# Performance work log

Hardware: AMD Instinct MI355X
Metric: run time of the kernel (lower is better)

The kernel has to match this reference:

```python
"""Hybrid YOCO-style decoder trunk: stick-breaking attention layer(s) followed by
dilated sliding-window attention layer(s) that all read one shared K/V.

Inputs:  x (BATCH, SEQ, D_MODEL) float32 plus learned parameters.
Output:  (BATCH, SEQ, D_MODEL) float32.
"""
import math
import jax, jax.numpy as jnp
from jax import lax

D_MODEL = 1024
BATCH = 16
SEQ = 2048
DEPTH = 2

N_HEADS = 16
HEAD_DIM = D_MODEL // N_HEADS
N_A_LAYERS = DEPTH // 2
N_B_LAYERS = DEPTH - N_A_LAYERS
Q_BLOCK = 128
DILATED_GROUPS = ((128, 1), (512, 4), (2048, 16))
N_GROUPS = len(DILATED_GROUPS)
NUM_BUCKETS = 32
MAX_DISTANCE = 2048
D_FF = -(-8 * D_MODEL // (3 * 256)) * 256
RMS_EPS = 1e-6
NEG_INF = -1e30


def rms_norm(x, g):
    xf = x.astype(jnp.float32)
    y = xf * lax.rsqrt(jnp.mean(xf * xf, axis=-1, keepdims=True) + RMS_EPS)
    return (y * g.astype(jnp.float32)).astype(x.dtype)


def swiglu(x, w_gate_up, w_down):
    gate, up = jnp.split(x @ w_gate_up, 2, axis=-1)
    return (jax.nn.silu(gate) * up) @ w_down


def stick_breaking_attention(q, k, v):
    """q,k,v: (B,H,S,dh). A[t,s] = beta_ts * prod_{s<j<t}(1-beta_tj), s<t, beta = sigmoid(q.k/sqrt(dh))."""
    b, h, s, dh = q.shape
    nb = s // Q_BLOCK
    scale = dh ** -0.5
    kf = k.astype(jnp.float32)
    vf = v.astype(jnp.float32)
    qb = q.reshape(b, h, nb, Q_BLOCK, dh).transpose(2, 0, 1, 3, 4)
    key_pos = jnp.arange(s)

    def one_block(args):
        q_blk, j = args
        z = jnp.einsum('bhqd,bhkd->bhqk', q_blk.astype(jnp.float32), kf) * scale
        q_pos = j * Q_BLOCK + jnp.arange(Q_BLOCK)
        strict = key_pos[None, :] < q_pos[:, None]
        log_stay = jnp.where(strict, jax.nn.log_sigmoid(-z), 0.0)
        after = jnp.concatenate([log_stay[..., 1:], jnp.zeros_like(log_stay[..., :1])], axis=-1)
        log_a = jax.nn.log_sigmoid(z) + lax.cumsum(after, axis=3, reverse=True)
        a = jnp.where(strict, jnp.exp(log_a), 0.0)
        return jnp.einsum('bhqk,bhkd->bhqd', a, vf)

    out = lax.map(one_block, (qb, jnp.arange(nb)))
    return out.transpose(1, 2, 0, 3, 4).reshape(b, h, s, dh).astype(q.dtype)


def mixer_a(xn, w_qkv, w_o):
    b, s, _ = xn.shape
    qkv = (xn @ w_qkv).reshape(b, s, 3, N_HEADS, HEAD_DIM)
    q = qkv[:, :, 0].transpose(0, 2, 1, 3)
    k = qkv[:, :, 1].transpose(0, 2, 1, 3)
    v = qkv[:, :, 2].transpose(0, 2, 1, 3)
    o = stick_breaking_attention(q, k, v)
    return o.transpose(0, 2, 1, 3).reshape(b, s, D_MODEL) @ w_o


def to_strided_blocks(t, dilation):
    """(B,S,H,dh) -> (B,d,H,nb,BLK,dh): residue class r holds positions r, r+d, r+2d, ..."""
    b, s, h, dh = t.shape
    L = s // dilation
    nb = -(-L // Q_BLOCK)
    t = t.reshape(b, L, dilation, h, dh).transpose(0, 2, 3, 1, 4)
    t = jnp.pad(t, ((0, 0), (0, 0), (0, 0), (0, nb * Q_BLOCK - L), (0, 0)))
    return t.reshape(b, dilation, h, nb, Q_BLOCK, dh)


def banded_keys(kb):
    """(B,d,H,nb,BLK,dh) -> (B,d,H,nb,2*BLK,dh): previous block followed by current block."""
    prev = jnp.concatenate([jnp.zeros_like(kb[:, :, :, :1]), kb[:, :, :, :-1]], axis=3)
    return jnp.concatenate([prev, kb], axis=4)


def from_strided_blocks(t, s):
    """(B,d,H,nb,BLK,...) -> (B,S,H,...)."""
    b, d, h, nb, blk = t.shape[:5]
    rest = t.shape[5:]
    L = s // d
    t = t.reshape((b, d, h, nb * blk) + rest)[:, :, :, :L]
    t = jnp.moveaxis(t, 3, 1)
    return t.reshape((b, s, h) + rest)


def relative_bucket(distance):
    """T5 unidirectional bucketing of non-negative token distance into NUM_BUCKETS."""
    max_exact = NUM_BUCKETS // 2
    n = jnp.maximum(distance, 0)
    large = max_exact + (jnp.log(jnp.maximum(n, 1).astype(jnp.float32) / max_exact)
                         / math.log(MAX_DISTANCE / max_exact)
                         * (NUM_BUCKETS - max_exact)).astype(jnp.int32)
    large = jnp.minimum(large, NUM_BUCKETS - 1)
    return jnp.where(n < max_exact, n, large)


def dilated_group_attention(qb, kk, vv, rel_bias, window, dilation):
    """qb: (B,d,H,nb,BLK,dh); kk,vv: (B,d,H,nb,2BLK,dh). Returns output and log-denominator."""
    nb = qb.shape[3]
    w_sub = window // dilation
    scale = HEAD_DIM ** -0.5
    i = jnp.arange(Q_BLOCK)[:, None]
    m = jnp.arange(2 * Q_BLOCK)[None, :]
    rel = Q_BLOCK + i - m
    band = (rel >= 0) & (rel <= w_sub)
    blk = jnp.arange(nb)[:, None, None]
    valid = band[None] & (blk * Q_BLOCK - Q_BLOCK + m[None] >= 0)
    bias = rel_bias[relative_bucket(rel * dilation)]
    bias = jnp.transpose(bias, (2, 0, 1))[:, None].astype(jnp.float32)
    s = jnp.einsum('brhnqd,brhnkd->brhnqk', qb.astype(jnp.float32), kk.astype(jnp.float32)) * scale + bias
    s = jnp.where(valid, s, NEG_INF)
    lse = jax.nn.logsumexp(s, axis=-1)
    p = jnp.exp(s - lse[..., None])
    o = jnp.einsum('brhnqk,brhnkd->brhnqd', p, vv.astype(jnp.float32))
    return o, lse


def shared_kv_from(x, g_kv, w_kv):
    """One K/V for every B layer: per dilation group, strided-gathered banded keys/values."""
    b, s, _ = x.shape
    kv = (rms_norm(x, g_kv) @ w_kv).reshape(b, s, N_GROUPS, 2, N_HEADS, HEAD_DIM)
    out = []
    for g, (_, dilation) in enumerate(DILATED_GROUPS):
        out.append(banded_keys(to_strided_blocks(kv[:, :, g, 0], dilation)))
        out.append(banded_keys(to_strided_blocks(kv[:, :, g, 1], dilation)))
    return out


def mixer_b(xn, shared_kv, w_q, w_o, rel_bias):
    b, s, _ = xn.shape
    q = (xn @ w_q).reshape(b, s, N_GROUPS, N_HEADS, HEAD_DIM)
    outs, lses = [], []
    for g, (window, dilation) in enumerate(DILATED_GROUPS):
        qb = to_strided_blocks(q[:, :, g], dilation)
        o, lse = dilated_group_attention(qb, shared_kv[2 * g], shared_kv[2 * g + 1], rel_bias, window, dilation)
        outs.append(from_strided_blocks(o, s))
        lses.append(from_strided_blocks(lse, s))
    o = jnp.stack(outs, axis=0)
    lse = jnp.stack(lses, axis=0)
    wts = jax.nn.softmax(lse, axis=0)
    o = jnp.sum(wts[..., None] * o, axis=0)
    return o.reshape(b, s, D_MODEL).astype(xn.dtype) @ w_o


def setup_inputs(seed: int = 0) -> dict:
    key = jax.random.key(seed)
    ks = jax.random.split(key, 12)
    f32 = jnp.float32
    d = D_MODEL
    x = jax.random.normal(ks[0], (BATCH, SEQ, d), f32)
    norm_gains = 1.0 + 0.1 * jax.random.normal(ks[1], (DEPTH, 4, d), f32)
    w_qkv_a = jax.random.normal(ks[2], (N_A_LAYERS, d, 3 * d), f32) * d ** -0.5
    w_o_a = jax.random.normal(ks[3], (N_A_LAYERS, d, d), f32) * d ** -0.5
    g_kv = 1.0 + 0.1 * jax.random.normal(ks[4], (d,), f32)
    w_kv_b = jax.random.normal(ks[5], (d, N_GROUPS * 2 * d), f32) * d ** -0.5
    w_q_b = jax.random.normal(ks[6], (N_B_LAYERS, d, N_GROUPS * d), f32) * d ** -0.5
    w_o_b = jax.random.normal(ks[7], (N_B_LAYERS, d, d), f32) * d ** -0.5
    rel_bias = 0.5 * jax.random.normal(ks[8], (NUM_BUCKETS, N_HEADS), f32)
    w_gate_up = jax.random.normal(ks[9], (DEPTH, d, 2 * D_FF), f32) * d ** -0.5
    w_down = jax.random.normal(ks[10], (DEPTH, D_FF, d), f32) * D_FF ** -0.5
    return {"x": x, "norm_gains": norm_gains, "w_qkv_a": w_qkv_a, "w_o_a": w_o_a,
            "g_kv": g_kv, "w_kv_b": w_kv_b, "w_q_b": w_q_b, "w_o_b": w_o_b,
            "rel_bias": rel_bias, "w_gate_up": w_gate_up, "w_down": w_down}


def reference(x, norm_gains, w_qkv_a, w_o_a, g_kv, w_kv_b, w_q_b, w_o_b, rel_bias, w_gate_up, w_down):
    shared_kv = None
    for layer in range(DEPTH):
        g = norm_gains[layer]
        h = rms_norm(x, g[0])
        if layer < N_A_LAYERS:
            h = mixer_a(h, w_qkv_a[layer], w_o_a[layer])
        else:
            if layer == N_A_LAYERS:
                shared_kv = shared_kv_from(x, g_kv, w_kv_b)
            j = layer - N_A_LAYERS
            h = mixer_b(h, shared_kv, w_q_b[j], w_o_b[j], rel_bias)
        x = x + rms_norm(h, g[1])
        h = swiglu(rms_norm(x, g[2]), w_gate_up[layer], w_down[layer])
        x = x + rms_norm(h, g[3])
    return x
```

## Files before the change

kernel.hip:

```cpp
#include <hip/hip_runtime.h>
#include <hip/hip_cooperative_groups.h>
#include <cstdio>
#include <cstdint>
namespace cg = cooperative_groups;
namespace pg8 {
#define PG8_LAS __attribute__((address_space(3)))
typedef unsigned short bf16_t;
typedef short bf16x8 __attribute__((ext_vector_type(8)));
typedef float f32x4 __attribute__((ext_vector_type(4)));
typedef unsigned u32x4 __attribute__((ext_vector_type(4)));
constexpr int BM = 256, BK = 64, HALF = 128, HTB = HALF * BK * 2  , STAGE_BYTES = 8 * HTB, NXCD = 8, WGM = 8;

__host__ __device__ __forceinline__ int lds_byte(int r, int c) { const int st = (r >> 4) * 2 + (c >> 5), rr = r & 15, cc = c & 31, ob = rr * 64 + cc * 2; return st * 1024 + (ob ^ (((ob >> 9) & 1) << 5)); }
__host__ __device__ __forceinline__ void stage_rc(int b, int& R, int& C) { const int st = b / 1024, sb = b % 1024, swz = sb ^ (((sb >> 9) & 1) << 5); R = (st >> 1) * 16 + swz / 64; C = (st & 1) * 32 + (swz % 64) / 2; }
__host__ __device__ __forceinline__ int perm32(int rho) { const int n = rho >> 4, i = rho & 15; return 8 * (i >> 2) + 4 * n + (i & 3); }

struct Unit { int pm, pn; };
struct Gemm { const bf16_t* A; const bf16_t* Bt; int M, N, K; };

struct StaticOrder {
    int nM, nN, nwg, G, c;
    __host__ __device__ void init(int M, int N, int G_, int c_) { nM = M / BM; nN = N / BM; nwg = nM * nN; G = G_; c = c_; }
    __host__ __device__ bool next(int i, Unit& u) const {
        const long L = (long)i * G + c; if (L >= nwg) return false;
// ... 15 lines not shown
    __device__ __forceinline__ void operator()(const f32x4 (&acc)[2][2][4][2], const Unit& u, int wr, int wc, int fr, int fq) const {
        const int row0 = u.pm * BM + wr * 64 + fr; const int col0 = u.pn * BM + wc * 32 + 8 * fq;
#pragma unroll
        for (int ai = 0; ai < 2; ++ai)
#pragma unroll
            for (int m = 0; m < 4; ++m) { bf16_t* rowp = O + (size_t)(row0 + ai * HALF + m * 16) * ldc + col0;
#pragma unroll
                for (int bj = 0; bj < 2; ++bj) { const f32x4 v0 = acc[ai][bj][m][0], v1 = acc[ai][bj][m][1];
                    u32x4 w; w.x = cvtpk(v0[0], v0[1]); w.y = cvtpk(v0[2], v0[3]); w.z = cvtpk(v1[0], v1[1]); w.w = cvtpk(v1[2], v1[3]);
                    *(u32x4*)(rowp + bj * HALF) = w; } }
    }
};
struct EpiSwiglu {
    static constexpr bool PERM = true, AFTER_DRAIN = false;
    bf16_t* O; int ldc;
    __device__ __forceinline__ float act(float g, float u) const { const float e = __builtin_amdgcn_exp2f(-1.4426950408889634f * g); return g * u * __builtin_amdgcn_rcpf(1.0f + e); }
    __device__ __forceinline__ void operator()(const f32x4 (&acc)[2][2][4][2], const Unit& u, int wr, int wc, int fr, int fq) const {
        const int row0 = u.pm * BM + wr * 64 + fr; const int col0 = u.pn * HALF + wc * 32 + 8 * fq;
#pragma unroll
        for (int ai = 0; ai < 2; ++ai)
#pragma unroll
            for (int m = 0; m < 4; ++m) { bf16_t* rowp = O + (size_t)(row0 + ai * HALF + m * 16) * ldc + col0;
                const f32x4 g0 = acc[ai][0][m][0], g1 = acc[ai][0][m][1], u0 = acc[ai][1][m][0], u1 = acc[ai][1][m][1];
                u32x4 w; w.x = cvtpk(act(g0[0], u0[0]), act(g0[1], u0[1])); w.y = cvtpk(act(g0[2], u0[2]), act(g0[3], u0[3]));
                w.z = cvtpk(act(g1[0], u1[0]), act(g1[1], u1[1])); w.w = cvtpk(act(g1[2], u1[2]), act(g1[3], u1[3]));
                *(u32x4*)rowp = w; }
    }
};

template <class Epi, class Sched, bool ALIGN_EPI = false, bool SP2 = false>
__device__ __forceinline__ void gemm_phase(PG8_LAS unsigned char* lds, const Gemm g, const Sched& S, const Epi& E) {
    const int tid = threadIdx.x, wid = __builtin_amdgcn_readfirstlane(tid >> 6), lane = tid & 63, wr = wid >> 2, wc = wid & 3, fr = lane & 15, fq = lane >> 4;
    const int K = g.K, nt = K / BK;
    unsigned voffA[2], voffB[2];
#pragma unroll
    for (int i = 0; i < 2; ++i) { int R, C; stage_rc(tid * 16 + i * 8192, R, C); const int Rb = Epi::PERM ? ((R & ~31) + perm32(R & 31)) : R;
        voffA[i] = (unsigned)(R * K + C) * 2u; voffB[i] = (unsigned)(Rb * K + C) * 2u; }
    const size_t kstep = (size_t)(BK * 2);
    const size_t hstep = (size_t)HALF * K * 2;
    const size_t tstep = 2 * hstep;
    const unsigned ldsw = (unsigned)wid * 1024u;
    const int aoff = lds_byte(wr * 64 + fr, fq * 8), boff = lds_byte(wc * 32 + fr, fq * 8);
#define PG8_SA(b, h) (((b) * 2 + (h)) * HTB)
#define PG8_SB(b, h) ((4 + (b) * 2 + (h)) * HTB)
#define PG8_STAGE(bufoff, gbase, voff) do { _Pragma("unroll") for (int _i = 0; _i < 2; ++_i) \
        __builtin_amdgcn_global_load_lds((const unsigned*)((const char*)(gbase) + (voff)[_i]), (PG8_LAS unsigned*)(lds + (bufoff) + ldsw + _i * 8192), 16, 0, 0); } while (0)
#define PG8_LDA(dst, b, h) do { _Pragma("unroll") for (int m = 0; m < 4; ++m) _Pragma("unroll") for (int k = 0; k < 2; ++k) dst[m][k] = *(const PG8_LAS bf16x8*)(lds + PG8_SA(b, h) + aoff + m * 2048 + k * 1024); } while (0)
#define PG8_LDB(dst, b, h) do { _Pragma("unroll") for (int n = 0; n < 2; ++n) _Pragma("unroll") for (int k = 0; k < 2; ++k) dst[n][k] = *(const PG8_LAS bf16x8*)(lds + PG8_SB(b, h) + boff + n * 2048 + k * 1024); } while (0)
#define PG8_MMA(ai, bj, At, Bt) do { __builtin_amdgcn_s_setprio(1); _Pragma("unroll") for (int m = 0; m < 4; ++m) _Pragma("unroll") for (int n = 0; n < 2; ++n) _Pragma("unroll") for (int k = 0; k < 2; ++k) \
        acc[ai][bj][m][n] = __builtin_amdgcn_mfma_f32_16x16x32_bf16(Bt[n][k], At[m][k], acc[ai][bj][m][n], 0, 0, 0); __builtin_amdgcn_s_setprio(0); } while (0)
#define PG8_WAIT_V(n) asm volatile("s_waitcnt vmcnt(" #n ")" ::: "memory")
#define PG8_WAIT_L(n) asm volatile("s_waitcnt lgkmcnt(" #n ")" ::: "memory")
#define PG8_BAR __builtin_amdgcn_s_barrier()
#define PG8_SCHED __builtin_amdgcn_sched_barrier(0)
    Unit cur, nxt; int ui = 0;
    if (!S.next(0, cur)) return;
    f32x4 acc[2][2][4][2];
#pragma unroll
    for (int a = 0; a < 2; ++a)
#pragma unroll
        for (int b = 0; b < 2; ++b)
#pragma unroll
            for (int m = 0; m < 4; ++m)
#pragma unroll
                for (int n = 0; n < 2; ++n) acc[a][b][m][n] = (f32x4){0.f, 0.f, 0.f, 0.f};
    bf16x8 At[4][2], B0[2][2], B1[2][2];
    const char* cA = (const char*)g.A + (size_t)cur.pm * tstep; const char* cB = (const char*)g.Bt + (size_t)cur.pn * tstep;
    S.a_ready(cur);
    if constexpr (SP2) {
        PG8_STAGE(PG8_SB(0, 0), cB, voffB); PG8_STAGE(PG8_SB(0, 1), cB + hstep, voffB); PG8_STAGE(PG8_SA(0, 0), cA, voffA); PG8_STAGE(PG8_SA(0, 1), cA + hstep, voffA);
        if (wr == 1) PG8_BAR;
        PG8_WAIT_V(2); PG8_BAR;
        PG8_STAGE(PG8_SB(1, 0), cB + kstep, voffB); PG8_STAGE(PG8_SA(1, 0), cA + kstep, voffA); PG8_STAGE(PG8_SB(1, 1), cB + hstep + kstep, voffB);
        PG8_WAIT_V(6); PG8_BAR;
    } else {
        PG8_STAGE(PG8_SB(0, 0), cB, voffB); PG8_STAGE(PG8_SA(0, 0), cA, voffA); PG8_STAGE(PG8_SB(0, 1), cB + hstep, voffB); PG8_STAGE(PG8_SA(0, 1), cA + hstep, voffA);
        if (wr == 1) PG8_BAR;
        PG8_WAIT_V(4); PG8_BAR;
        PG8_STAGE(PG8_SB(1, 0), cB + kstep, voffB); PG8_STAGE(PG8_SA(1, 0), cA + kstep, voffA); PG8_STAGE(PG8_SB(1, 1), cB + hstep + kstep, voffB);
// ... 52 lines not shown
    }
    PG8_WAIT_V(0);
    if constexpr (!ALIGN_EPI) { if (wr == 0) PG8_BAR; }
    PG8_BAR;
    if constexpr (Epi::AFTER_DRAIN) { E.fused(acc, cur, wr, wc, fr, fq, lds, wid, lane); S.done(cur); }
#undef PG8_SA
#undef PG8_SB
#undef PG8_STAGE
#undef PG8_LDA
#undef PG8_LDB
#undef PG8_MMA
#undef PG8_WAIT_V
#undef PG8_WAIT_L
#undef PG8_BAR
#undef PG8_SCHED
}
}

#define LAS __attribute__((address_space(3)))
typedef pg8::bf16_t bf16_t; typedef pg8::bf16x8 bf16x8; typedef pg8::f32x4 f32x4; typedef pg8::u32x4 u32x4;
typedef float f32x16 __attribute__((ext_vector_type(16)));
typedef unsigned u32x2 __attribute__((ext_vector_type(2)));
typedef short v4i16_t __attribute__((ext_vector_type(4)));
using pg8::cvtpk;

constexpr int BATCH = 16, SEQ = 2048, DM = 1024, NH = 16, HD = 64, DFF = 2816, MROWS = BATCH * SEQ;
constexpr float RMS_EPS = 1e-6f;
constexpr float LOG2E = 1.4426950408889634f;
constexpr float QSCALE = 0.125f * LOG2E;
constexpr size_t MiB = 1u << 20;
constexpr size_t WS_WQKVA = 1 * MiB, WS_WOA = 7 * MiB, WS_WGU0 = 9 * MiB, WS_WD0 = 20 * MiB, WS_WB = 26 * MiB  , WS_WOB = 44 * MiB,
                 WS_WGU1 = 46 * MiB, WS_WD1 = 57 * MiB, WS_BIAS = 63 * MiB, WS_XN = 65 * MiB, WS_QKV = 129 * MiB, WS_ACT = 129 * MiB  ,
                 WS_OB = 321 * MiB, WS_H = 385 * MiB, WS_LSE0 = 449 * MiB, WS_LSE1 = 451 * MiB, WS_END = 453 * MiB;
constexpr int LDS_BYTES = 147456;

struct Params { const float *x, *gains, *w_qkv_a, *w_o_a, *g_kv, *w_kv_b, *w_q_b, *w_o_b, *rel_bias, *w_gu, *w_down; float* out; unsigned char* ws; };

#define LDS_WAIT() asm volatile("s_waitcnt lgkmcnt(0)" ::: "memory")
__device__ __forceinline__ float wave_sum(float v) {
#pragma unroll
    for (int o = 1; o < 64; o <<= 1) v += __shfl_xor(v, o);
    return v;
}
__device__ __forceinline__ int crow(int r, int hi) { return (r & 3) + 8 * (r >> 2) + 4 * hi; }
__device__ __forceinline__ float bf_lo(unsigned w) { return __uint_as_float(w << 16); }
__device__ __forceinline__ float bf_hi(unsigned w) { return __uint_as_float(w & 0xffff0000u); }

__device__ __forceinline__ void conv_item(const float* __restrict__ W, int ldw, int col, int K, const float* __restrict__ gain, float scale, bf16_t* WT, int drow, LAS float* scr, int kb, int lane) {
    const int k0 = 64 * kb;
#pragma unroll 8
    for (int i = 0; i < 32; ++i) { const int kk = 2 * i + (lane >> 5); const float v = W[(size_t)(k0 + kk) * ldw + col + (lane & 31)];
        const float gs = gain ? gain[k0 + kk] * scale : scale; scr[kk * 33 + (lane & 31)] = v * gs; }
    LDS_WAIT();
    const int c = lane & 7;
#pragma unroll
    for (int j = 0; j < 4; ++j) { const int n = (lane >> 3) + 8 * j; const LAS float* s = scr + (8 * c) * 33 + n;
        u32x4 o; o.x = cvtpk(s[0 * 33], s[1 * 33]); o.y = cvtpk(s[2 * 33], s[3 * 33]); o.z = cvtpk(s[4 * 33], s[5 * 33]); o.w = cvtpk(s[6 * 33], s[7 * 33]);
        *(u32x4*)(WT + (size_t)(drow + n) * K + k0 + 8 * c) = o; }
    LDS_WAIT();
}
template <int MODE> __device__ __forceinline__ void conv_seg(const float* src, int ld, int col0, int ncols, int K, const float* gain, float scale, bf16_t* dst, int drow0,
                                                             LAS float* scr, int gw, int NGW, int& off, int lane) {
    const int nblk = ncols >> 5, items = nblk * (K >> 6);
    int it0 = gw - (off % NGW); if (it0 < 0) it0 += NGW; off += items;
    for (int it = it0; it < items; it += NGW) {
        const int kb = it / nblk, nb = it - kb * nblk, c = 32 * nb; int drow;
        if (MODE == 1) { const int upf = c >= DFF ? 1 : 0, cc = c - upf * DFF; drow = 256 * (cc >> 7) + 128 * upf + (cc & 127); } else drow = drow0 + c;
// ... 112 lines not shown
    const int vlane = (4 * hh + ((lane & 15) >> 2)) * 64 + ((lane >> 4) & 1) * 32 + (lane & 3) * 8;
    LAS unsigned* flags = (LAS unsigned*)(lds + 32768);
    const int lkey = tid >> 3, lc = tid & 7;
    const int kwoff = lc * 1024 + ((lkey ^ lc) << 4), vwoff = 16384 + (lc >> 2) * 4096 + lkey * 64 + (lc & 3) * 16;
    for (int u = blockIdx.x; u < BATCH * NH * 8; u += gridDim.x) {
        const int bh = u >> 3, qb = ((u & 7) + (u >> 8)) & 7, b = bh >> 4, h = bh & 15;
        const size_t rowbase = (size_t)b * SEQ; const int q0 = qb * 256, R0 = q0 + 32 * wid;
        bf16x8 qf[4];
        { const bf16_t* qp = QKV + (rowbase + R0 + r32) * 3072 + h * 64 + 8 * hh;
#pragma unroll
          for (int dk = 0; dk < 4; ++dk) qf[dk] = *(const bf16x8*)(qp + 16 * dk); }
        const bf16_t* kvg = QKV + (rowbase + lkey) * 3072 + 1024 + h * 64 + 8 * lc;
        const int NT = 4 * qb + 4;
        { const bf16_t* kg = kvg + (size_t)(64 * (NT - 1)) * 3072; const u32x4 kr = *(const u32x4*)kg, vr = *(const u32x4*)(kg + 1024);
          *(LAS u32x4*)(lds + kwoff) = kr; *(LAS u32x4*)(lds + vwoff) = vr; }
        __syncthreads();
        float carry = 1.0f; f32x16 o[2]; o[0] = f32x16{}; o[1] = f32x16{};
        int cur = 0;
        for (int kt = NT - 1; kt >= 0; --kt) {
            u32x4 kr, vr;
            if (kt > 0) { const bf16_t* kg = kvg + (size_t)(64 * (kt - 1)) * 3072; kr = *(const u32x4*)kg; vr = *(const u32x4*)(kg + 1024); }
            const int diff = R0 - 64 * kt;
            const LAS unsigned char* kbuf = lds + cur * 8192; const LAS unsigned char* vbuf = lds + 16384 + cur * 8192 + vlane;
            if (diff >= 64) { sb_subtile<false>(kbuf, vbuf, 1, qf, kaddr, carry, o, r32, hh); sb_subtile<false>(kbuf, vbuf, 0, qf, kaddr, carry, o, r32, hh); }
            else if (diff == 32) { sb_subtile<true>(kbuf, vbuf, 1, qf, kaddr, carry, o, r32, hh); sb_subtile<false>(kbuf, vbuf, 0, qf, kaddr, carry, o, r32, hh); }
            else if (diff == 0) { sb_subtile<true>(kbuf, vbuf, 0, qf, kaddr, carry, o, r32, hh); }
            if (kt > 0) { *(LAS u32x4*)(lds + (cur ^ 1) * 8192 + kwoff) = kr; *(LAS u32x4*)(lds + (cur ^ 1) * 8192 + vwoff) = vr; }
            if (lane == 0) flags[cur * 8 + wid] = __any(carry >= 1.17549435e-38f) ? 1u : 0u;
            __syncthreads();
            const u32x4 f0 = *(const LAS u32x4*)(flags + cur * 8), f1 = *(const LAS u32x4*)(flags + cur * 8 + 4);
            cur ^= 1;
            if (((f0.x | f0.y) | (f0.z | f0.w) | (f1.x | f1.y) | (f1.z | f1.w)) == 0u) break;
        }
        bf16_t* op = O + (rowbase + R0) * DM + h * 64 + r32;
#pragma unroll
        for (int r = 0; r < 16; ++r) { const int qq = crow(r, hh);
#pragma unroll
            for (int dh = 0; dh < 2; ++dh) op[(size_t)qq * DM + 32 * dh] = (bf16_t)(cvtpk(o[dh][r], 0.f) & 0xffffu); }
    }
}

template <int DL, bool FINAL> __device__ __forceinline__ void attnB_phase(LAS unsigned char* lds, const bf16_t* __restrict__ QKV, bf16_t* O, float* lse_out, const float* __restrict__ BT,
                                                                          const bf16_t* O1, const float* lse0, const float* lse1, int tid, int lane, int wid) {
    constexpr int NB = 16 / DL;
    const int r32 = lane & 31, hh = lane >> 5, half = wid >> 2, wq = wid & 3, ht = tid & 255;
    LAS unsigned char* kb = lds + half * 65536; LAS unsigned char* vb = kb + 32768;
    LAS float* bl = (LAS float*)(lds + 131072 + half * 768);
    LAS float* scr = (LAS float*)(lds + 131072 + 1536 + wid * 256);
    int kaddr[4];
#pragma unroll
    for (int dk = 0; dk < 4; ++dk) { const int c = 2 * dk + hh; kaddr[dk] = c * 4096 + ((r32 ^ c) << 4); }
    const int vlane = (4 * hh + ((lane & 15) >> 2)) * 64 + ((lane >> 4) & 1) * 32 + (lane & 3) * 8;
    const int key_in = ht >> 3, c8 = ht & 7;
    for (int p = blockIdx.x; p < BATCH * NH * 8; p += gridDim.x) {
        const int u = 2 * p + half, bh = u >> 4, cc = u & 15, b = bh >> 4, h = bh & 15, rr = cc / NB, n = cc % NB;
        __syncthreads();
#pragma unroll
        for (int batch = 0; batch < 2; ++batch) {
            if (batch == 0 && n == 0) continue;
            u32x4 kr[4], vr[4];
#pragma unroll
            for (int i = 0; i < 4; ++i) { const int m = 32 * (batch * 4 + i) + key_in; const int idx = (n - 1) * 128 + m;
                const bf16_t* kg = QKV + ((size_t)b * SEQ + (size_t)(idx * DL + rr)) * 3072 + 1024 + h * 64 + 8 * c8; kr[i] = *(const u32x4*)kg; vr[i] = *(const u32x4*)(kg + 1024); }
#pragma unroll
            for (int i = 0; i < 4; ++i) { const int m = 32 * (batch * 4 + i) + key_in;
                *(LAS u32x4*)(kb + c8 * 4096 + ((m ^ c8) << 4)) = kr[i]; *(LAS u32x4*)(vb + (c8 >> 2) * 16384 + m * 64 + (c8 & 3) * 16) = vr[i]; }
        }
        if (ht < 192) bl[ht] = BT[h * 192 + ht];
        bf16x8 qf[4];
        { const int i = 32 * wq + r32; const bf16_t* qp = QKV + ((size_t)b * SEQ + (size_t)((n * 128 + i) * DL + rr)) * 3072 + h * 64 + 8 * hh;
#pragma unroll
          for (int dk = 0; dk < 4; ++dk) qf[dk] = *(const bf16x8*)(qp + 16 * dk); }
        __syncthreads();
        const int jstart = (n == 0) ? (4 - wq) : 0;
        const LAS float* blp = bl + 160 + r32 - 4 * hh;
        f32x16 S[5];
        float mx = -INFINITY;
#pragma unroll
        for (int jj = 0; jj < 5; ++jj) {
            if (jj >= jstart) {
                f32x16 s = {};
#pragma unroll
                for (int dk = 0; dk < 4; ++dk) { const bf16x8 kf = *(const LAS bf16x8*)(kb + kaddr[dk] + (wq + jj) * 512); s = __builtin_amdgcn_mfma_f32_32x32x16_bf16(kf, qf[dk], s, 0, 0, 0); }
#pragma unroll
                for (int r = 0; r < 16; ++r) { const int kk = crow(r, hh); float v = s[r] + blp[-(32 * jj + (r & 3) + 8 * (r >> 2))];
                    if (jj == 0) v = (kk >= r32) ? v : -INFINITY;
                    if (jj == 4) v = (kk <= r32) ? v : -INFINITY;
                    s[r] = v; mx = fmaxf(mx, v); }
                S[jj] = s;
            } else {
#pragma unroll
                for (int r = 0; r < 16; ++r) S[jj][r] = -INFINITY;
            }
        }
        mx = fmaxf(mx, __shfl_xor(mx, 32));
        float l = 0.f; f32x16 o[2]; o[0] = f32x16{}; o[1] = f32x16{};
#pragma unroll
        for (int jj = 0; jj < 5; ++jj) {
            float pe[16];
#pragma unroll
            for (int r = 0; r < 16; ++r) { pe[r] = __builtin_amdgcn_exp2f(S[jj][r] - mx); l += pe[r]; }
            if (jj >= jstart) {
                const bf16x8 pf0 = pack8(pe), pf1 = pack8(pe + 8);
#pragma unroll
                for (int dh = 0; dh < 2; ++dh) {
                    const LAS unsigned char* vp = vb + dh * 16384 + (32 * (wq + jj)) * 64 + vlane;
                    const bf16x8 v0 = vfrag(vp), v1 = vfrag(vp + 16 * 64);
                    o[dh] = __builtin_amdgcn_mfma_f32_32x32x16_bf16(pf0, v0, o[dh], 0, 0, 0);
                    o[dh] = __builtin_amdgcn_mfma_f32_32x32x16_bf16(pf1, v1, o[dh], 0, 0, 0);
                }
            }
        }
        l += __shfl_xor(l, 32);
        const float lse2 = mx + __builtin_amdgcn_logf(l);
        if (hh == 0) { scr[r32] = __builtin_amdgcn_rcpf(l); scr[32 + r32] = lse2; }
        const size_t rowq0 = (size_t)b * SEQ + (size_t)((n * 128 + 32 * wq) * DL + rr);
        if (!FINAL) { if (hh == 0) lse_out[(rowq0 + (size_t)r32 * DL) * 16 + h] = lse2; }
        LDS_WAIT();
#pragma unroll
        for (int r = 0; r < 16; ++r) { const int qq = crow(r, hh); const size_t row = rowq0 + (size_t)qq * DL; const float linv = scr[qq];
            bf16_t* op = O + row * DM + h * 64 + r32;
            if (!FINAL) {
#pragma unroll
                for (int dh = 0; dh < 2; ++dh) op[32 * dh] = (bf16_t)(cvtpk(o[dh][r] * linv, 0.f) & 0xffffu);
            } else {
                const float l0 = lse0[row * 16 + h], l1 = lse1[row * 16 + h], l2 = scr[32 + qq];
                const float M = fmaxf(fmaxf(l0, l1), l2); const float e0 = __builtin_amdgcn_exp2f(l0 - M), e1 = __builtin_amdgcn_exp2f(l1 - M), e2 = __builtin_amdgcn_exp2f(l2 - M);
                const float inv = __builtin_amdgcn_rcpf(e0 + e1 + e2); const float w0 = e0 * inv, w1 = e1 * inv, w2 = e2 * inv * linv;
                const bf16_t* o1p = O1 + row * DM + h * 64 + r32;
#pragma unroll
                for (int dh = 0; dh < 2; ++dh) { const float a0 = __uint_as_float((unsigned)op[32 * dh] << 16), a1 = __uint_as_float((unsigned)o1p[32 * dh] << 16);
                    op[32 * dh] = (bf16_t)(cvtpk(w0 * a0 + w1 * a1 + w2 * o[dh][r], 0.f) & 0xffffu); }
            }
        }
    }
}

#define XB_TMO      128
#define XB_XCNT(j)  (256  + 64 * (j))
#define XB_XSUB(j)  (1280 + 64 * (j))
#define XB_XGEN(j)  (2304 + 64 * (j))
#define XB_TOP      3328
#define XB_TOPGEN   3392
#define XCD_BAR_WORDS 3456
#define XB_SPIN_CAP (1u << 18)

__device__ __forceinline__ unsigned xb_ld(unsigned* p)              { return __hip_atomic_load(p, __ATOMIC_RELAXED, __HIP_MEMORY_SCOPE_AGENT); }
__device__ __forceinline__ unsigned xb_add(unsigned* p, unsigned v) { return __hip_atomic_fetch_add(p, v, __ATOMIC_RELAXED, __HIP_MEMORY_SCOPE_AGENT); }
__device__ __forceinline__ unsigned xb_xcc_id() { return (unsigned)__builtin_amdgcn_s_getreg((3 << 11) | 20) & 0xFu; }
#define XB_SPIN(cond, bar) do { unsigned _sp = 0; while (cond) { __builtin_amdgcn_s_sleep(1); \
    if ((++_sp & 255u) == 0u) { if (xb_ld(&(bar)[XB_TMO])) break; if (_sp > XB_SPIN_CAP) { atomicAdd(&(bar)[XB_TMO], 1u); break; } } } } while (0)

struct XcdBarrier {
    unsigned* bar; unsigned x;
    volatile LAS unsigned* st;
};

__device__ __forceinline__ XcdBarrier xcd_barrier_post(unsigned* bar, volatile LAS unsigned* st) {
    XcdBarrier b; b.bar = bar; b.x = xb_xcc_id(); b.st = st;
    if (threadIdx.x == 0) (void)xb_add(&bar[XB_XCNT(b.x)], 1u);
    return b;
}
__device__ __forceinline__ void xcd_barrier_complete(unsigned* bar, unsigned x, unsigned& nloc, unsigned& nx) {
    const unsigned G = gridDim.x * gridDim.y * gridDim.z;
    unsigned sum, cnt, mine, sp = 0u;
    for (;;) {
        sum = 0u; cnt = 0u; mine = 0u;
#pragma unroll
        for (unsigned j = 0; j < 16; ++j) { const unsigned c = xb_ld(&bar[XB_XCNT(j)]); sum += c; cnt += (c > 0u) ? 1u : 0u; mine = (j == x) ? c : mine; }
        if (sum == G) break;
        __builtin_amdgcn_s_sleep(1);
        if ((++sp & 255u) == 0u) { if (xb_ld(&bar[XB_TMO])) break; if (sp > XB_SPIN_CAP) { atomicAdd(&bar[XB_TMO], 1u); break; } }
    }
    nloc = mine > 0u ? mine : 1u; nx = cnt > 0u ? cnt : 1u;
}

__device__ __forceinline__ void xcd_barrier(const XcdBarrier& b) {
    asm volatile("s_waitcnt vmcnt(0)" ::: "memory");
    __syncthreads();
    if (threadIdx.x == 0) {
        unsigned* bar = b.bar;
        __builtin_amdgcn_s_waitcnt(0);
        unsigned nloc = b.st[0], nx = b.st[1];
        if (nloc == 0u) { xcd_barrier_complete(bar, b.x, nloc, nx); b.st[0] = nloc; b.st[1] = nx; }
        const unsigned old = xb_add(&bar[XB_XSUB(b.x)], 1u);
        const unsigned gen = old / nloc;
        if (old + 1u == (gen + 1u) * nloc) {
            __builtin_amdgcn_fence(__ATOMIC_RELEASE, "agent");
            asm volatile("s_waitcnt vmcnt(0)" ::: "memory");
            const unsigned og = xb_add(&bar[XB_TOP], 1u);
            const unsigned tg = og / nx;
            if (og + 1u == (tg + 1u) * nx) xb_add(&bar[XB_TOPGEN], 1u);
            else XB_SPIN(xb_ld(&bar[XB_TOPGEN]) == tg, bar);
            __builtin_amdgcn_fence(__ATOMIC_ACQUIRE, "agent");
            xb_add(&bar[XB_XGEN(b.x)], 1u);
            asm volatile("s_waitcnt vmcnt(0)" ::: "memory");
        } else {
            XB_SPIN(xb_ld(&bar[XB_XGEN(b.x)]) == gen, bar);
            __builtin_amdgcn_fence(__ATOMIC_ACQUIRE, "agent");
            asm volatile("s_waitcnt vmcnt(0)" ::: "memory");
        }
    }
    __syncthreads();
}

constexpr int PROBE_BAR = 0;
constexpr int PROBE_DUP = -1;
enum { K_PRO = 0, K_GS, K_GW, K_NR, K_AA, K_AB0, K_AB1, K_AB2 };
__global__ void __launch_bounds__(512, 2) yoco_fwd(Params P) {
    extern __shared__ __attribute__((aligned(16))) unsigned char lds_raw[];
    LAS unsigned char* lds = (LAS unsigned char*)lds_raw;
    cg::grid_group grid = cg::this_grid();
    volatile LAS unsigned* xst = (volatile LAS unsigned*)(lds + LDS_BYTES - 16);
    if (threadIdx.x < 4) xst[threadIdx.x] = 0u;
    __syncthreads();
    XcdBarrier xb = xcd_barrier_post((unsigned*)P.ws, xst);
    grid.sync();
#define PH_BEGIN() int tid = threadIdx.x; asm volatile("" : "+v"(tid)); const int lane = tid & 63, wid = __builtin_amdgcn_readfirstlane(tid >> 6); \
        unsigned char* ws = P.ws; asm volatile("" : "+s"(ws)); (void)lane; (void)wid;
#define BARRIER() do { for (int k_ = 0; k_ < 1 + PROBE_BAR; ++k_) xcd_barrier(xb); } while (0)
#define REPS(ph) for (int rep_ = 0; rep_ < ((PROBE_DUP == (ph)) ? 2 : 1); ++rep_)
#define PH_GS(ph, AOFF, BOFF, N_, K_, OOFF) { PH_BEGIN(); REPS(ph) { pg8::Gemm g{(const bf16_t*)(ws + (AOFF)), (const bf16_t*)(ws + (BOFF)), MROWS, N_, K_}; pg8::StaticOrder S; S.init(MROWS, N_, (int)gridDim.x, (int)blockIdx.x); \
        pg8::EpiStore E{(bf16_t*)(ws + (OOFF)), N_}; pg8::gemm_phase<pg8::EpiStore, pg8::StaticOrder, true, true>(lds, g, S, E); } } BARRIER();
#define PH_GW(ph, BOFF) { PH_BEGIN(); REPS(ph) { pg8::Gemm g{(const bf16_t*)(ws + WS_XN), (const bf16_t*)(ws + (BOFF)), MROWS, 2 * DFF, DM}; pg8::StaticOrder S; S.init(MROWS, 2 * DFF, (int)gridDim.x, (int)blockIdx.x); \
        pg8::EpiSwiglu E{(bf16_t*)(ws + WS_ACT), DFF}; pg8::gemm_phase<pg8::EpiSwiglu, pg8::StaticOrder, true, true>(lds, g, S, E); } } BARRIER();
#define PH_NR(ph, GI, XIN, XNO) { PH_BEGIN(); REPS(ph) { norm_res_phase((const bf16_t*)(ws + WS_H), P.gains + (GI) * DM, XIN, P.out, XNO, lane, wid); } }
    { PH_BEGIN(); REPS(0) { prologue(P, lds, tid, lane, wid); } } BARRIER();
    PH_GS(1, WS_XN, WS_WQKVA, 3072, 1024, WS_QKV)
    { PH_BEGIN(); REPS(2) { attnA_phase(lds, (const bf16_t*)(ws + WS_QKV), (bf16_t*)(ws + WS_OB), tid, lane, wid); } } BARRIER();
    PH_GS(3, WS_OB, WS_WOA, 1024, 1024, WS_H)
    PH_NR(4, 1, P.x, (bf16_t*)(ws + WS_XN)) BARRIER();
// ... 39 lines not shown
```

Before: 2.716 ms.

## Pipeline dilated-attention K/V blocks per head, stage outputs through LDS, trim registers

The dilated sliding-window attention phase now loops over all eight query blocks of one batch-head in a persistent iteration. It reuses the previously loaded K/V block through a two-slot LDS ring and prefetches the next block's K/V and Q into registers while the current block computes. Softmax becomes an online running max that rescales only when the max grows by a margin. Attention outputs (including the final three-way LSE combine) are staged through LDS so global stores are 16-byte row-coalesced, and the stick-breaking output gets the same treatment. Smaller tweaks include a single GEMM load offset plus stride to save registers and forcing barrier values into scalar registers. The cost is a larger LDS footprint, extra block-level barriers and more live registers for the prefetch.

Result: faster. 2.578 ms (-5.1%).

```diff
diff --git a/kernel.hip b/kernel.hip
--- a/kernel.hip
+++ b/kernel.hip
@@ -71,10 +71,10 @@
 __device__ __forceinline__ void gemm_phase(PG8_LAS unsigned char* lds, const Gemm g, const Sched& S, const Epi& E) {
     const int tid = threadIdx.x, wid = __builtin_amdgcn_readfirstlane(tid >> 6), lane = tid & 63, wr = wid >> 2, wc = wid & 3, fr = lane & 15, fq = lane >> 4;
     const int K = g.K, nt = K / BK;
-    unsigned voffA[2], voffB[2];
-#pragma unroll
-    for (int i = 0; i < 2; ++i) { int R, C; stage_rc(tid * 16 + i * 8192, R, C); const int Rb = Epi::PERM ? ((R & ~31) + perm32(R & 31)) : R;
-        voffA[i] = (unsigned)(R * K + C) * 2u; voffB[i] = (unsigned)(Rb * K + C) * 2u; }
+    unsigned voffA, voffB;
+    { int R, C; stage_rc(tid * 16, R, C); const int Rb = Epi::PERM ? ((R & ~31) + perm32(R & 31)) : R;
+        voffA = (unsigned)(R * K + C) * 2u; voffB = (unsigned)(Rb * K + C) * 2u; }
+    const size_t rstep = (size_t)64 * K * 2;
     const size_t kstep = (size_t)(BK * 2);
     const size_t hstep = (size_t)HALF * K * 2;
     const size_t tstep = 2 * hstep;
@@ -83,7 +83,7 @@
 #define PG8_SA(b, h) (((b) * 2 + (h)) * HTB)
 #define PG8_SB(b, h) ((4 + (b) * 2 + (h)) * HTB)
 #define PG8_STAGE(bufoff, gbase, voff) do { _Pragma("unroll") for (int _i = 0; _i < 2; ++_i) \
-        __builtin_amdgcn_global_load_lds((const unsigned*)((const char*)(gbase) + (voff)[_i]), (PG8_LAS unsigned*)(lds + (bufoff) + ldsw + _i * 8192), 16, 0, 0); } while (0)
+        __builtin_amdgcn_global_load_lds((const unsigned*)((const char*)(gbase) + _i * rstep + (voff)), (PG8_LAS unsigned*)(lds + (bufoff) + ldsw + _i * 8192), 16, 0, 0); } while (0)
 #define PG8_LDA(dst, b, h) do { _Pragma("unroll") for (int m = 0; m < 4; ++m) _Pragma("unroll") for (int k = 0; k < 2; ++k) dst[m][k] = *(const PG8_LAS bf16x8*)(lds + PG8_SA(b, h) + aoff + m * 2048 + k * 1024); } while (0)
 #define PG8_LDB(dst, b, h) do { _Pragma("unroll") for (int n = 0; n < 2; ++n) _Pragma("unroll") for (int k = 0; k < 2; ++k) dst[n][k] = *(const PG8_LAS bf16x8*)(lds + PG8_SB(b, h) + boff + n * 2048 + k * 1024); } while (0)
 #define PG8_MMA(ai, bj, At, Bt) do { __builtin_amdgcn_s_setprio(1); _Pragma("unroll") for (int m = 0; m < 4; ++m) _Pragma("unroll") for (int n = 0; n < 2; ++n) _Pragma("unroll") for (int k = 0; k < 2; ++k) \
@@ -202,7 +202,7 @@
 constexpr size_t WS_WQKVA = 1 * MiB, WS_WOA = 7 * MiB, WS_WGU0 = 9 * MiB, WS_WD0 = 20 * MiB, WS_WB = 26 * MiB  , WS_WOB = 44 * MiB,
                  WS_WGU1 = 46 * MiB, WS_WD1 = 57 * MiB, WS_BIAS = 63 * MiB, WS_XN = 65 * MiB, WS_QKV = 129 * MiB, WS_ACT = 129 * MiB  ,
                  WS_OB = 321 * MiB, WS_H = 385 * MiB, WS_LSE0 = 449 * MiB, WS_LSE1 = 451 * MiB, WS_END = 453 * MiB;
-constexpr int LDS_BYTES = 147456;
+constexpr int LDS_BYTES = 155648;
 
 struct Params { const float *x, *gains, *w_qkv_a, *w_o_a, *g_kv, *w_kv_b, *w_q_b, *w_o_b, *rel_bias, *w_gu, *w_down; float* out; unsigned char* ws; };
 
@@ -381,11 +381,16 @@
             cur ^= 1;
             if (((f0.x | f0.y) | (f0.z | f0.w) | (f1.x | f1.y) | (f1.z | f1.w)) == 0u) break;
         }
-        bf16_t* op = O + (rowbase + R0) * DM + h * 64 + r32;
-#pragma unroll
-        for (int r = 0; r < 16; ++r) { const int qq = crow(r, hh);
-#pragma unroll
-            for (int dh = 0; dh < 2; ++dh) op[(size_t)qq * DM + 32 * dh] = (bf16_t)(cvtpk(o[dh][r], 0.f) & 0xffffu); }
+        { LAS bf16_t* stg = (LAS bf16_t*)(lds + 36864 + wid * 4096);
+#pragma unroll
+          for (int r = 0; r < 16; ++r) { const int qq = crow(r, hh);
+#pragma unroll
+              for (int dh = 0; dh < 2; ++dh) stg[qq * 64 + 32 * dh + r32] = (bf16_t)(cvtpk(o[dh][r], 0.f) & 0xffffu); }
+          LDS_WAIT();
+          bf16_t* op = O + (rowbase + R0) * DM + h * 64;
+#pragma unroll
+          for (int i = 0; i < 4; ++i) { const int row = (lane >> 3) + 8 * i, ch = lane & 7; const u32x4 v = *(const LAS u32x4*)(stg + row * 64 + ch * 8); *(u32x4*)(op + (size_t)row * DM + ch * 8) = v; }
+          LDS_WAIT(); }
     }
 }
 
@@ -393,96 +398,118 @@
                                                                           const bf16_t* O1, const float* lse0, const float* lse1, int tid, int lane, int wid) {
     constexpr int NB = 16 / DL;
     const int r32 = lane & 31, hh = lane >> 5, half = wid >> 2, wq = wid & 3, ht = tid & 255;
-    LAS unsigned char* kb = lds + half * 65536; LAS unsigned char* vb = kb + 32768;
+    LAS unsigned char* hb = lds + half * 65536;
     LAS float* bl = (LAS float*)(lds + 131072 + half * 768);
-    LAS float* scr = (LAS float*)(lds + 131072 + 1536 + wid * 256);
+    LAS float* scr = (LAS float*)(lds + 131072 + 1536 + wid * 512);
+    LAS bf16_t* stg = (LAS bf16_t*)(lds + 131072 + 1536 + 4096 + wid * 2048);
     int kaddr[4];
 #pragma unroll
-    for (int dk = 0; dk < 4; ++dk) { const int c = 2 * dk + hh; kaddr[dk] = c * 4096 + ((r32 ^ c) << 4); }
-    const int vlane = (4 * hh + ((lane & 15) >> 2)) * 64 + ((lane >> 4) & 1) * 32 + (lane & 3) * 8;
+    for (int dk = 0; dk < 4; ++dk) { const int c = 2 * dk + hh; kaddr[dk] = c * 2048 + ((r32 ^ c) << 4); }
+    const int vlane = 16384 + (4 * hh + ((lane & 15) >> 2)) * 64 + ((lane >> 4) & 1) * 32 + (lane & 3) * 8;
     const int key_in = ht >> 3, c8 = ht & 7;
-    for (int p = blockIdx.x; p < BATCH * NH * 8; p += gridDim.x) {
-        const int u = 2 * p + half, bh = u >> 4, cc = u & 15, b = bh >> 4, h = bh & 15, rr = cc / NB, n = cc % NB;
+    const int kwo = c8 * 2048 + ((key_in ^ c8) << 4), vwo = 16384 + (c8 >> 2) * 8192 + key_in * 64 + (c8 & 3) * 16;
+#define BLK_ISSUE(nblk, rres) do { _Pragma("unroll") for (int i_ = 0; i_ < 4; ++i_) { const bf16_t* kg_ = kvbase + (size_t)(((nblk) * 128 + 32 * i_ + key_in) * DL + (rres)) * 3072; \
+        kr[i_] = *(const u32x4*)kg_; vr[i_] = *(const u32x4*)(kg_ + 1024); } } while (0)
+#define BLK_WRITE(slot) do { _Pragma("unroll") for (int i_ = 0; i_ < 4; ++i_) { *(LAS u32x4*)(hb + (slot) * 32768 + kwo + 512 * i_) = kr[i_]; *(LAS u32x4*)(hb + (slot) * 32768 + vwo + 2048 * i_) = vr[i_]; } } while (0)
+    for (int hidx = blockIdx.x; hidx < BATCH * NH; hidx += gridDim.x) {
+        const int ub = (2 * hidx + half) * 8, bh = ub >> 4, b = bh >> 4, h = bh & 15;
+        const bf16_t* kvbase = QKV + (size_t)b * SEQ * 3072 + 1024 + h * 64 + 8 * c8;
+        const bf16_t* qbase = QKV + (size_t)b * SEQ * 3072 + h * 64 + 8 * hh;
+        u32x4 kr[4], vr[4]; bf16x8 qf[4];
         __syncthreads();
-#pragma unroll
-        for (int batch = 0; batch < 2; ++batch) {
-            if (batch == 0 && n == 0) continue;
-            u32x4 kr[4], vr[4];
-#pragma unroll
-            for (int i = 0; i < 4; ++i) { const int m = 32 * (batch * 4 + i) + key_in; const int idx = (n - 1) * 128 + m;
-                const bf16_t* kg = QKV + ((size_t)b * SEQ + (size_t)(idx * DL + rr)) * 3072 + 1024 + h * 64 + 8 * c8; kr[i] = *(const u32x4*)kg; vr[i] = *(const u32x4*)(kg + 1024); }
-#pragma unroll
-            for (int i = 0; i < 4; ++i) { const int m = 32 * (batch * 4 + i) + key_in;
-                *(LAS u32x4*)(kb + c8 * 4096 + ((m ^ c8) << 4)) = kr[i]; *(LAS u32x4*)(vb + (c8 >> 2) * 16384 + m * 64 + (c8 & 3) * 16) = vr[i]; }
-        }
-        if (ht < 192) bl[ht] = BT[h * 192 + ht];
-        bf16x8 qf[4];
-        { const int i = 32 * wq + r32; const bf16_t* qp = QKV + ((size_t)b * SEQ + (size_t)((n * 128 + i) * DL + rr)) * 3072 + h * 64 + 8 * hh;
+        { const int cc = ub & 15, rr = cc / NB, n = cc % NB;
+          BLK_ISSUE(n, rr); BLK_WRITE(n & 1);
+          if (n > 0) { BLK_ISSUE(n - 1, rr); BLK_WRITE((n - 1) & 1); }
+          if (ht < 192) bl[ht] = BT[h * 192 + ht];
+          const bf16_t* qp = qbase + (size_t)((n * 128 + 32 * wq + r32) * DL + rr) * 3072;
 #pragma unroll
           for (int dk = 0; dk < 4; ++dk) qf[dk] = *(const bf16x8*)(qp + 16 * dk); }
         __syncthreads();
-        const int jstart = (n == 0) ? (4 - wq) : 0;
-        const LAS float* blp = bl + 160 + r32 - 4 * hh;
-        f32x16 S[5];
-        float mx = -INFINITY;
-#pragma unroll
-        for (int jj = 0; jj < 5; ++jj) {
-            if (jj >= jstart) {
-                f32x16 s = {};
-#pragma unroll
-                for (int dk = 0; dk < 4; ++dk) { const bf16x8 kf = *(const LAS bf16x8*)(kb + kaddr[dk] + (wq + jj) * 512); s = __builtin_amdgcn_mfma_f32_32x32x16_bf16(kf, qf[dk], s, 0, 0, 0); }
-#pragma unroll
-                for (int r = 0; r < 16; ++r) { const int kk = crow(r, hh); float v = s[r] + blp[-(32 * jj + (r & 3) + 8 * (r >> 2))];
-                    if (jj == 0) v = (kk >= r32) ? v : -INFINITY;
-                    if (jj == 4) v = (kk <= r32) ? v : -INFINITY;
-                    s[r] = v; mx = fmaxf(mx, v); }
-                S[jj] = s;
-            } else {
-#pragma unroll
-                for (int r = 0; r < 16; ++r) S[jj][r] = -INFINITY;
-            }
-        }
-        mx = fmaxf(mx, __shfl_xor(mx, 32));
-        float l = 0.f; f32x16 o[2]; o[0] = f32x16{}; o[1] = f32x16{};
-#pragma unroll
-        for (int jj = 0; jj < 5; ++jj) {
-            float pe[16];
-#pragma unroll
-            for (int r = 0; r < 16; ++r) { pe[r] = __builtin_amdgcn_exp2f(S[jj][r] - mx); l += pe[r]; }
-            if (jj >= jstart) {
-                const bf16x8 pf0 = pack8(pe), pf1 = pack8(pe + 8);
-#pragma unroll
-                for (int dh = 0; dh < 2; ++dh) {
-                    const LAS unsigned char* vp = vb + dh * 16384 + (32 * (wq + jj)) * 64 + vlane;
-                    const bf16x8 v0 = vfrag(vp), v1 = vfrag(vp + 16 * 64);
-                    o[dh] = __builtin_amdgcn_mfma_f32_32x32x16_bf16(pf0, v0, o[dh], 0, 0, 0);
-                    o[dh] = __builtin_amdgcn_mfma_f32_32x32x16_bf16(pf1, v1, o[dh], 0, 0, 0);
+        for (int i = 0; i < 8; ++i) {
+            const int cc = (ub + i) & 15, rr = cc / NB, n = cc % NB;
+            bf16x8 qn[4]; int n2 = 0;
+            if (i < 7) { const int cc2 = (ub + i + 1) & 15, rr2 = cc2 / NB; n2 = cc2 % NB; BLK_ISSUE(n2, rr2);
+                const bf16_t* qp = qbase + (size_t)((n2 * 128 + 32 * wq + r32) * DL + rr2) * 3072;
+#pragma unroll
+                for (int dk = 0; dk < 4; ++dk) qn[dk] = *(const bf16x8*)(qp + 16 * dk); }
+            const int jstart = (n == 0) ? (4 - wq) : 0;
+            const int par = (n - 1) & 1;
+            const LAS float* blp = bl + 160 + r32 - 4 * hh;
+            float mx = -INFINITY, l = 0.f; f32x16 o[2]; o[0] = f32x16{}; o[1] = f32x16{};
+#pragma unroll
+            for (int jj = 0; jj < 5; ++jj) {
+                if (jj >= jstart) {
+                    const int j = wq + jj; const LAS unsigned char* kb = hb + (par ^ (j >> 2)) * 32768 + (j & 3) * 512;
+                    f32x16 s = {};
+#pragma unroll
+                    for (int dk = 0; dk < 4; ++dk) { const bf16x8 kf = *(const LAS bf16x8*)(kb + kaddr[dk]); s = __builtin_amdgcn_mfma_f32_32x32x16_bf16(kf, qf[dk], s, 0, 0, 0); }
+                    float rm = -INFINITY;
+#pragma unroll
+                    for (int r = 0; r < 16; ++r) { const int kk = crow(r, hh); float v = s[r] + blp[-(32 * jj + (r & 3) + 8 * (r >> 2))];
+                        if (jj == 0) v = (kk >= r32) ? v : -INFINITY;
+                        if (jj == 4) v = (kk <= r32) ? v : -INFINITY;
+                        s[r] = v; rm = fmaxf(rm, v); }
+                    rm = fmaxf(rm, __shfl_xor(rm, 32));
+                    const bool up = rm > mx + 8.0f;
+                    if (__any(up)) {
+                        const float mnew = up ? rm : mx; const float f = __builtin_amdgcn_exp2f(mx - mnew); l *= f; mx = mnew;
+                        if (hh == 0) scr[r32] = f;
+                        LDS_WAIT();
+#pragma unroll
+                        for (int r = 0; r < 16; ++r) { const float fr = scr[crow(r, hh)]; o[0][r] *= fr; o[1][r] *= fr; }
+                        LDS_WAIT();
+                    }
+                    float pe[16];
+#pragma unroll
+                    for (int r = 0; r < 16; ++r) { pe[r] = __builtin_amdgcn_exp2f(s[r] - mx); l += pe[r]; }
+                    const bf16x8 pf0 = pack8(pe), pf1 = pack8(pe + 8);
+                    const LAS unsigned char* vb = hb + (par ^ (j >> 2)) * 32768 + (j & 3) * 2048 + vlane;
+#pragma unroll
+                    for (int dh = 0; dh < 2; ++dh) {
+                        const bf16x8 v0 = vfrag(vb + dh * 8192), v1 = vfrag(vb + dh * 8192 + 16 * 64);
+                        o[dh] = __builtin_amdgcn_mfma_f32_32x32x16_bf16(pf0, v0, o[dh], 0, 0, 0);
+                        o[dh] = __builtin_amdgcn_mfma_f32_32x32x16_bf16(pf1, v1, o[dh], 0, 0, 0);
+                    }
                 }
             }
+            l += __shfl_xor(l, 32);
+            const float lse2 = mx + __builtin_amdgcn_logf(l);
+            const size_t rowq0 = (size_t)b * SEQ + (size_t)((n * 128 + 32 * wq) * DL + rr);
+            if (hh == 0) { scr[r32] = __builtin_amdgcn_rcpf(l);
+                if (!FINAL) lse_out[(rowq0 + (size_t)r32 * DL) * 16 + h] = lse2;
+                else { const size_t rg = (rowq0 + (size_t)r32 * DL) * 16 + h; const float l0 = lse0[rg], l1 = lse1[rg];
+                    const float M = fmaxf(fmaxf(l0, l1), lse2); const float e0 = __builtin_amdgcn_exp2f(l0 - M), e1 = __builtin_amdgcn_exp2f(l1 - M), e2 = __builtin_amdgcn_exp2f(lse2 - M);
+                    const float inv = __builtin_amdgcn_rcpf(e0 + e1 + e2); scr[32 + r32] = e0 * inv; scr[64 + r32] = e1 * inv; scr[96 + r32] = e2 * inv; } }
+            LDS_WAIT();
+            float linv[16];
+#pragma unroll
+            for (int r = 0; r < 16; ++r) linv[r] = scr[crow(r, hh)];
+#pragma unroll
+            for (int dh = 0; dh < 2; ++dh) {
+#pragma unroll
+                for (int r = 0; r < 16; ++r) stg[crow(r, hh) * 32 + r32] = (bf16_t)(cvtpk(o[dh][r] * linv[r], 0.f) & 0xffffu);
+                LDS_WAIT();
+#pragma unroll
+                for (int i = 0; i < 2; ++i) { const int row = (lane >> 2) + 16 * i, ch = lane & 3; u32x4 v = *(const LAS u32x4*)(stg + row * 32 + ch * 8);
+                    bf16_t* op = O + (rowq0 + (size_t)row * DL) * DM + h * 64 + 32 * dh + ch * 8;
+                    if (FINAL) { const u32x4 a0 = *(const u32x4*)op, a1 = *(const u32x4*)(O1 + (rowq0 + (size_t)row * DL) * DM + h * 64 + 32 * dh + ch * 8);
+                        const float w0 = scr[32 + row], w1 = scr[64 + row], w2 = scr[96 + row];
+#define CMB(c) cvtpk(w0 * bf_lo(a0.c) + w1 * bf_lo(a1.c) + w2 * bf_lo(v.c), w0 * bf_hi(a0.c) + w1 * bf_hi(a1.c) + w2 * bf_hi(v.c))
+                        u32x4 w; w.x = CMB(x); w.y = CMB(y); w.z = CMB(z); w.w = CMB(w); v = w;
+#undef CMB
+                    }
+                    *(u32x4*)op = v; }
+                LDS_WAIT();
+            }
+            __syncthreads();
+            if (i < 7) { BLK_WRITE(n2 & 1);
+#pragma unroll
+                for (int dk = 0; dk < 4; ++dk) qf[dk] = qn[dk]; }
+            __syncthreads();
         }
-        l += __shfl_xor(l, 32);
-        const float lse2 = mx + __builtin_amdgcn_logf(l);
-        if (hh == 0) { scr[r32] = __builtin_amdgcn_rcpf(l); scr[32 + r32] = lse2; }
-        const size_t rowq0 = (size_t)b * SEQ + (size_t)((n * 128 + 32 * wq) * DL + rr);
-        if (!FINAL) { if (hh == 0) lse_out[(rowq0 + (size_t)r32 * DL) * 16 + h] = lse2; }
-        LDS_WAIT();
-#pragma unroll
-        for (int r = 0; r < 16; ++r) { const int qq = crow(r, hh); const size_t row = rowq0 + (size_t)qq * DL; const float linv = scr[qq];
-            bf16_t* op = O + row * DM + h * 64 + r32;
-            if (!FINAL) {
-#pragma unroll
-                for (int dh = 0; dh < 2; ++dh) op[32 * dh] = (bf16_t)(cvtpk(o[dh][r] * linv, 0.f) & 0xffffu);
-            } else {
-                const float l0 = lse0[row * 16 + h], l1 = lse1[row * 16 + h], l2 = scr[32 + qq];
-                const float M = fmaxf(fmaxf(l0, l1), l2); const float e0 = __builtin_amdgcn_exp2f(l0 - M), e1 = __builtin_amdgcn_exp2f(l1 - M), e2 = __builtin_amdgcn_exp2f(l2 - M);
-                const float inv = __builtin_amdgcn_rcpf(e0 + e1 + e2); const float w0 = e0 * inv, w1 = e1 * inv, w2 = e2 * inv * linv;
-                const bf16_t* o1p = O1 + row * DM + h * 64 + r32;
-#pragma unroll
-                for (int dh = 0; dh < 2; ++dh) { const float a0 = __uint_as_float((unsigned)op[32 * dh] << 16), a1 = __uint_as_float((unsigned)o1p[32 * dh] << 16);
-                    op[32 * dh] = (bf16_t)(cvtpk(w0 * a0 + w1 * a1 + w2 * o[dh][r], 0.f) & 0xffffu); }
-            }
-        }
-    }
+    }
+#undef BLK_ISSUE
+#undef BLK_WRITE
 }
 
 #define XB_TMO      128
@@ -528,11 +555,11 @@
     asm volatile("s_waitcnt vmcnt(0)" ::: "memory");
     __syncthreads();
     if (threadIdx.x == 0) {
-        unsigned* bar = b.bar;
+        unsigned* bar = b.bar; asm volatile("" : "+s"(bar)); unsigned bx = b.x; asm volatile("" : "+s"(bx));
         __builtin_amdgcn_s_waitcnt(0);
         unsigned nloc = b.st[0], nx = b.st[1];
-        if (nloc == 0u) { xcd_barrier_complete(bar, b.x, nloc, nx); b.st[0] = nloc; b.st[1] = nx; }
-        const unsigned old = xb_add(&bar[XB_XSUB(b.x)], 1u);
+        if (nloc == 0u) { xcd_barrier_complete(bar, bx, nloc, nx); b.st[0] = nloc; b.st[1] = nx; }
+        const unsigned old = xb_add(&bar[XB_XSUB(bx)], 1u);
         const unsigned gen = old / nloc;
         if (old + 1u == (gen + 1u) * nloc) {
             __builtin_amdgcn_fence(__ATOMIC_RELEASE, "agent");
@@ -542,10 +569,10 @@
             if (og + 1u == (tg + 1u) * nx) xb_add(&bar[XB_TOPGEN], 1u);
             else XB_SPIN(xb_ld(&bar[XB_TOPGEN]) == tg, bar);
             __builtin_amdgcn_fence(__ATOMIC_ACQUIRE, "agent");
-            xb_add(&bar[XB_XGEN(b.x)], 1u);
+            xb_add(&bar[XB_XGEN(bx)], 1u);
             asm volatile("s_waitcnt vmcnt(0)" ::: "memory");
         } else {
-            XB_SPIN(xb_ld(&bar[XB_XGEN(b.x)]) == gen, bar);
+            XB_SPIN(xb_ld(&bar[XB_XGEN(bx)]) == gen, bar);
             __builtin_amdgcn_fence(__ATOMIC_ACQUIRE, "agent");
             asm volatile("s_waitcnt vmcnt(0)" ::: "memory");
         }
```
